# Kernel tuning notes

Measured on AMD Instinct MI355X. Metric: run time of the kernel, lower is better.

The kernel has to match this reference:

```python
"""One inference step of a 1-layer hybrid streaming encoder (Griffin-style parallel branches).

Each layer: RMSNorm -> one combined input projection whose columns are split among
  (a) stick-breaking attention (8 heads x 64, no softmax, no positional encoding, strictly causal per frame)
  (b) short gated convolution mixer (512 channels: y = B * conv3(C * x_in), causal depthwise width 3)
  (c) two per-channel sigmoid branch gates (D_MODEL wide each);
each branch is projected to D_MODEL, merged by its gate, then one output projection; residual add;
RMSNorm -> squared-ReLU MLP (4*D_MODEL); residual add; per-layer input embedding p[i] projected to
D_MODEL and gated by sigmoid of a projection of the RMSNormed residual; residual add. Final RMSNorm.

Inputs:
  x_prompt (BATCH, SEQ, D_MODEL), x_sample (DEC_BATCH, DEC_SEQ, D_MODEL)
  p_prompt (DEPTH, BATCH, SEQ, 256), p_sample (DEPTH, DEC_BATCH, DEC_SEQ, 256)
  cache_k, cache_v (DEPTH, DEC_BATCH, PAST_LEN, N_HEADS, HEAD_DIM)  K/V rows of the cached frames
  cache_conv (DEPTH, DEC_BATCH, CONV_K-1, CONV_WIDTH)              last conv input rows
Output tuple:
  (y_prompt (BATCH, SEQ, D_MODEL),
   y_sample (DEC_BATCH, DEC_SEQ, D_MODEL),
   k_prompt (DEPTH, BATCH, SEQ, N_HEADS, HEAD_DIM), v_prompt (same),
   conv_prompt (DEPTH, BATCH, CONV_K-1, CONV_WIDTH),
   k_sample (DEPTH, DEC_BATCH, DEC_SEQ, N_HEADS, HEAD_DIM), v_sample (same),
   conv_sample (DEPTH, DEC_BATCH, CONV_K-1, CONV_WIDTH))
"""
import math
import jax, jax.numpy as jnp
from jax import lax
import numpy as np

D_MODEL = 1024
BATCH = 4
SEQ = 8192
DEPTH = 1
DEC_BATCH = 32
DEC_SEQ = 32
PAST_LEN = 2048

N_HEADS = 8
HEAD_DIM = 64
SB_WIDTH = N_HEADS * HEAD_DIM
CONV_WIDTH = 512
CONV_K = 3
PLE_DIM = 256
D_FF = 4 * D_MODEL
Q_BLOCK = 128
EPS = 1e-6
SPLITS = tuple(int(s) for s in np.cumsum([SB_WIDTH, SB_WIDTH, SB_WIDTH, CONV_WIDTH, CONV_WIDTH, CONV_WIDTH, D_MODEL]))
N_PROJ = 3 * SB_WIDTH + 3 * CONV_WIDTH + 2 * D_MODEL


def rmsnorm(x, g):
    xf = x.astype(jnp.float32)
    y = xf * lax.rsqrt(jnp.mean(xf * xf, axis=-1, keepdims=True) + EPS)
    return y.astype(x.dtype) * g


def stick_breaking(q, k, v, q_pos, k_pos):
    """q (B,Tq,H,D), k/v (B,Tk,H,D), q_pos (Tq,), k_pos (Tk,). Strictly causal (s < t).
    A[t,s] = beta[t,s] * prod_{s<j<t} (1 - beta[t,j]), in log space."""
    scale = 1.0 / math.sqrt(HEAD_DIM)
    z = jnp.einsum('bqhd,bkhd->bhqk', q.astype(jnp.float32), k.astype(jnp.float32)) * scale
    mask = k_pos[None, :] < q_pos[:, None]
    log_1m = jnp.where(mask, jax.nn.log_sigmoid(-z), 0.0)
    tail = lax.cumsum(log_1m, axis=3, reverse=True) - log_1m
    a = jnp.where(mask, jnp.exp(jax.nn.log_sigmoid(z) + tail), 0.0)
    out = jnp.einsum('bhqk,bkhd->bqhd', a, v.astype(jnp.float32))
    return out.astype(v.dtype)


def sb_prompt(q, k, v):
    """Sweep 128-query blocks over the whole prompt; keys are all prompt frames (masked)."""
    b, t, h, d = q.shape
    nb = t // Q_BLOCK
    qb = q.reshape(b, nb, Q_BLOCK, h, d).swapaxes(0, 1)
    pos = jnp.arange(t, dtype=jnp.int32).reshape(nb, Q_BLOCK)
    kpos = jnp.arange(t, dtype=jnp.int32)
    out = lax.map(lambda a: stick_breaking(a[0], k, v, a[1], kpos), (qb, pos))
    return out.swapaxes(0, 1).reshape(b, t, h, d)


def causal_conv(u, buf, w):
    """Depthwise causal conv of width CONV_K. u (B,T,C), buf (B,CONV_K-1,C), w (CONV_K,C)."""
    t = u.shape[1]
    up = jnp.concatenate([buf, u], axis=1)
    y = sum(w[j] * up[:, j:j + t] for j in range(CONV_K))
    return y, up[:, -(CONV_K - 1):]


def layer(x, p, attend, conv_buf, g_mix, w_in, conv_w, w_attn_out, w_conv_out, w_o,
          g_ffn, w_up, w_down, g_ple, w_ple_gate, w_ple):
    b, t, _ = x.shape
    h = rmsnorm(x, g_mix)
    proj = h @ w_in
    q, k, v, cb, cc, cx, ga, gc = jnp.split(proj, SPLITS, axis=-1)
    q = q.reshape(b, t, N_HEADS, HEAD_DIM)
    k = k.reshape(b, t, N_HEADS, HEAD_DIM)
    v = v.reshape(b, t, N_HEADS, HEAD_DIM)
    y_attn = attend(q, k, v).reshape(b, t, SB_WIDTH) @ w_attn_out
    conv_out, new_buf = causal_conv(cc * cx, conv_buf, conv_w)
    y_conv = (cb * conv_out) @ w_conv_out
    merged = jax.nn.sigmoid(ga) * y_attn + jax.nn.sigmoid(gc) * y_conv
    x = x + merged @ w_o
    f = jnp.square(jax.nn.relu(rmsnorm(x, g_ffn) @ w_up)) @ w_down
    x = x + f
    x = x + jax.nn.sigmoid(rmsnorm(x, g_ple) @ w_ple_gate) * (p @ w_ple)
    return x, k, v, new_buf


def setup_inputs(seed: int = 0) -> dict:
    key = jax.random.key(seed)
    ks = jax.random.split(key, 24)
    f32 = jnp.float32
    n = lambda k, shape, s: jax.random.normal(k, shape, f32) * s
    return {
        "x_prompt": n(ks[0], (BATCH, SEQ, D_MODEL), 1.0),
        "x_sample": n(ks[1], (DEC_BATCH, DEC_SEQ, D_MODEL), 1.0),
        "p_prompt": n(ks[2], (DEPTH, BATCH, SEQ, PLE_DIM), 1.0),
        "p_sample": n(ks[3], (DEPTH, DEC_BATCH, DEC_SEQ, PLE_DIM), 1.0),
        "cache_k": n(ks[4], (DEPTH, DEC_BATCH, PAST_LEN, N_HEADS, HEAD_DIM), 1.0),
        "cache_v": n(ks[5], (DEPTH, DEC_BATCH, PAST_LEN, N_HEADS, HEAD_DIM), 1.0),
        "cache_conv": n(ks[6], (DEPTH, DEC_BATCH, CONV_K - 1, CONV_WIDTH), 1.0),
        "g_mix": 1.0 + n(ks[7], (DEPTH, D_MODEL), 0.02),
        "w_in": n(ks[8], (DEPTH, D_MODEL, N_PROJ), D_MODEL ** -0.5),
        "conv_w": n(ks[9], (DEPTH, CONV_K, CONV_WIDTH), CONV_K ** -0.5),
        "w_attn_out": n(ks[10], (DEPTH, SB_WIDTH, D_MODEL), SB_WIDTH ** -0.5),
        "w_conv_out": n(ks[11], (DEPTH, CONV_WIDTH, D_MODEL), CONV_WIDTH ** -0.5),
        "w_o": n(ks[12], (DEPTH, D_MODEL, D_MODEL), D_MODEL ** -0.5),
        "g_ffn": 1.0 + n(ks[13], (DEPTH, D_MODEL), 0.02),
        "w_up": n(ks[14], (DEPTH, D_MODEL, D_FF), D_MODEL ** -0.5),
        "w_down": n(ks[15], (DEPTH, D_FF, D_MODEL), D_FF ** -0.5),
        "g_ple": 1.0 + n(ks[16], (DEPTH, D_MODEL), 0.02),
        "w_ple_gate": n(ks[17], (DEPTH, D_MODEL, D_MODEL), D_MODEL ** -0.5),
        "w_ple": n(ks[18], (DEPTH, PLE_DIM, D_MODEL), PLE_DIM ** -0.5),
        "g_final": 1.0 + n(ks[19], (D_MODEL,), 0.02),
    }


def reference(x_prompt, x_sample, p_prompt, p_sample, cache_k, cache_v, cache_conv,
              g_mix, w_in, conv_w, w_attn_out, w_conv_out, w_o,
              g_ffn, w_up, w_down, g_ple, w_ple_gate, w_ple, g_final):
    xp, xs = x_prompt, x_sample
    kp_l, vp_l, cp_l, ks_l, vs_l, cs_l = [], [], [], [], [], []
    for i in range(DEPTH):
        w = (g_mix[i], w_in[i], conv_w[i], w_attn_out[i], w_conv_out[i], w_o[i],
             g_ffn[i], w_up[i], w_down[i], g_ple[i], w_ple_gate[i], w_ple[i])
        buf0 = jnp.zeros((xp.shape[0], CONV_K - 1, CONV_WIDTH), xp.dtype)
        xp, kp, vp, cp = layer(xp, p_prompt[i], sb_prompt, buf0, *w)
        ck, cv = cache_k[i], cache_v[i]
        past = ck.shape[1]

        def sb_sample(q, k, v, ck=ck, cv=cv, past=past):
            t = q.shape[1]
            kk = jnp.concatenate([ck, k], axis=1)
            vv = jnp.concatenate([cv, v], axis=1)
            q_pos = past + jnp.arange(t, dtype=jnp.int32)
            k_pos = jnp.arange(past + t, dtype=jnp.int32)
            return stick_breaking(q, kk, vv, q_pos, k_pos)

        xs, ks_, vs_, cs = layer(xs, p_sample[i], sb_sample, cache_conv[i], *w)
        kp_l.append(kp); vp_l.append(vp); cp_l.append(cp)
        ks_l.append(ks_); vs_l.append(vs_); cs_l.append(cs)
    y_prompt = rmsnorm(xp, g_final)
    y_sample = rmsnorm(xs, g_final)
    return (y_prompt, y_sample,
            jnp.stack(kp_l), jnp.stack(vp_l), jnp.stack(cp_l),
            jnp.stack(ks_l), jnp.stack(vs_l), jnp.stack(cs_l))
```

## Files before the change

kernel.hip:

```cpp
#include <hip/hip_runtime.h>
#include <hip/hip_cooperative_groups.h>
#include <cstdio>
#include <cstdint>
namespace cg = cooperative_groups;

#define DI __device__ __forceinline__
typedef unsigned short bf16_t;
typedef short bf16x8 __attribute__((ext_vector_type(8)));
typedef float f32x4 __attribute__((ext_vector_type(4)));
typedef float f32x2 __attribute__((ext_vector_type(2)));
typedef float f32x16 __attribute__((ext_vector_type(16)));
typedef unsigned u32x4 __attribute__((ext_vector_type(4)));
typedef unsigned u32x2 __attribute__((ext_vector_type(2)));
typedef __bf16 bf16v2 __attribute__((ext_vector_type(2)));

constexpr int D = 1024, NPROJ = 5120, MP = 32768, MS = 1024, M = MP + MS, SEQ = 8192, DSEQ = 32, PAST = 2048;
constexpr int NH = 8, HD = 64, SBW = 512, CW = 512, PLE = 256, DFF = 4096, P4W = 4096;
constexpr float EPS = 1e-6f;
constexpr size_t O_Y = 0, O_KP = (size_t)M * D, O_VP = O_KP + (size_t)MP * SBW, O_CP = O_VP + (size_t)MP * SBW,
                 O_KS = O_CP + 4 * 2 * CW, O_VS = O_KS + (size_t)MS * SBW, O_CS = O_VS + (size_t)MS * SBW;
constexpr size_t W_IN = 0, W_AO = W_IN + (size_t)NPROJ * D * 2, W_CO = W_AO + (size_t)D * SBW * 2, W_O = W_CO + (size_t)D * CW * 2,
                 W_UP = W_O + (size_t)D * D * 2, W_DN = W_UP + (size_t)DFF * D * 2, W_PG = W_DN + (size_t)D * DFF * 2,
                 W_PL = W_PG + (size_t)D * D * 2, W_RS0 = W_PL + (size_t)D * PLE * 2, W_SS = W_RS0 + (size_t)M * 4,
                 W_PB = W_SS + (size_t)3 * M * 4, W_RA = W_PB + (size_t)M * PLE * 2, W_RB = W_RA + (size_t)M * D * 2,
// ... 40 lines not shown
  f(acc, brow2, bcol2, wid2 >> 2, wid2 & 3, lane2 & 15, lane2 >> 4);
}
template <class Sched>
DI void gemm_stream(const int ld, const Sched& sch) {
  char* lds = (char*)dyn_lds;
  int tid = threadIdx.x; asm volatile("" : "+v"(tid));
  const int wid = tid >> 6, lane = tid & 63, wr = wid >> 2, wc = wid & 3, fr = lane & 15, fq = lane >> 4;
  const int wbase = __builtin_amdgcn_readfirstlane((tid & ~63) * 16);
  unsigned voff0, voff1;
  { int r_, c_; stage_rc(tid * 16, r_, c_); voff0 = (unsigned)(r_ * ld + c_) * 2u; stage_rc(tid * 16 + 8192, r_, c_); voff1 = (unsigned)(r_ * ld + c_) * 2u; }
  const size_t kstep = (size_t)BK * 2, hstep = (size_t)HALF * ld * 2;
#define SA(b, h) (((b) * 2 + (h)) * (HT * 2))
#define SB(b, h) ((4 + (b) * 2 + (h)) * (HT * 2))
#define STAGE(bufoff, gbase) do { const char* _ub = (gbase); \
    __builtin_amdgcn_global_load_lds((const unsigned*)(_ub + voff0), (unsigned*)(lds + (bufoff) + wbase), 16, 0, 0); \
    __builtin_amdgcn_global_load_lds((const unsigned*)(_ub + voff1), (unsigned*)(lds + (bufoff) + wbase + 8192), 16, 0, 0); } while (0)
#define LDA(dst, b, h) for (int m = 0; m < 4; ++m) for (int k = 0; k < 2; ++k) \
    dst[m][k] = *reinterpret_cast<const bf16x8*>(lds + SA(b, h) + lds_byte(wr * 64 + m * 16 + fr, k * 32 + fq * 8))
#define LDB(dst, b, h) for (int n = 0; n < 2; ++n) for (int k = 0; k < 2; ++k) \
    dst[n][k] = *reinterpret_cast<const bf16x8*>(lds + SB(b, h) + lds_byte(wc * 32 + n * 16 + fr, k * 32 + fq * 8))
#define MMA(ai, bj, At_, Bt_) do { __builtin_amdgcn_s_setprio(1); \
    for (int m = 0; m < 4; ++m) for (int n = 0; n < 2; ++n) for (int k = 0; k < 2; ++k) \
      acc[ai][bj][m][n] = __builtin_amdgcn_mfma_f32_16x16x32_bf16(Bt_[n][k], At_[m][k], acc[ai][bj][m][n], 0, 0, 0); \
    __builtin_amdgcn_s_setprio(0); } while (0)
#define WAIT_V(n) asm volatile("s_waitcnt vmcnt(" #n ")" ::: "memory")
#define WAIT_L(n) asm volatile("s_waitcnt lgkmcnt(" #n ")" ::: "memory")
#define BAR __builtin_amdgcn_s_barrier()
#define SCHED __builtin_amdgcn_sched_barrier(0)
  Item cur, nxt; int ui = 0;
  if (!sch.next(0, cur)) return;
  acc_t acc = {};
  bf16x8 At[4][2], B0[2][2], B1[2][2];
  const char* cA = cur.cA; const char* cB = cur.cB;
  STAGE(SB(0, 0), cB); STAGE(SA(0, 0), cA); STAGE(SB(0, 1), cB + hstep); STAGE(SA(0, 1), cA + hstep);
  if (wr == 1) BAR;
  WAIT_V(4); BAR;
  STAGE(SB(1, 0), cB + kstep); STAGE(SA(1, 0), cA + kstep); STAGE(SB(1, 1), cB + hstep + kstep);
  WAIT_V(6); BAR;
  for (;;) {
    const bool has_next = sch.next(ui + 1, nxt);
    const char* nA = has_next ? nxt.cA : cA; const char* nB = has_next ? nxt.cB : cB;
    const int nt = cur.nt;
    for (int t = 0; t < nt; t += 2) {
      const bool last = (t == nt - 2);
      const char* a1 = cA + (size_t)(t + 1) * kstep;
      const char* a2 = last ? nA : cA + (size_t)(t + 2) * kstep; const char* b2 = last ? nB : cB + (size_t)(t + 2) * kstep;
      const char* a3 = a2 + kstep; const char* b3 = b2 + kstep;
      LDB(B0, 0, 0); SCHED; LDA(At, 0, 0); STAGE(SA(1, 1), a1 + hstep);
      WAIT_L(8); BAR; WAIT_L(0); MMA(0, 0, At, B0); BAR; SCHED;
      LDB(B1, 0, 1); STAGE(SB(0, 0), b2);
      BAR; WAIT_L(0); MMA(0, 1, At, B1); BAR;
      LDA(At, 0, 1); STAGE(SA(0, 0), a2);
      BAR; WAIT_L(0); MMA(1, 0, At, B0); BAR; SCHED;
      STAGE(SB(0, 1), b2 + hstep);
      WAIT_V(6); BAR; MMA(1, 1, At, B1); BAR;
      LDB(B0, 1, 0); SCHED; LDA(At, 1, 0); STAGE(SA(0, 1), a2 + hstep);
      WAIT_L(8); BAR; WAIT_L(0); MMA(0, 0, At, B0); BAR; SCHED;
      LDB(B1, 1, 1); STAGE(SB(1, 0), b3);
      BAR; WAIT_L(0); MMA(0, 1, At, B1); BAR;
      LDA(At, 1, 1); STAGE(SA(1, 0), a3);
      BAR; WAIT_L(0); MMA(1, 0, At, B0); BAR; SCHED;
      STAGE(SB(1, 1), b3 + hstep);
      WAIT_V(6); BAR; MMA(1, 1, At, B1); BAR;
    }
    const bool keep = sch.epi(acc, cur);
    if (!has_next) break;
    if (!keep) {
#pragma unroll
      for (int a_ = 0; a_ < 2; ++a_)
#pragma unroll
        for (int b_ = 0; b_ < 2; ++b_)
#pragma unroll
          for (int m = 0; m < 4; ++m)
#pragma unroll
            for (int n = 0; n < 2; ++n) acc[a_][b_][m][n] = (f32x4){0.f, 0.f, 0.f, 0.f}; }
    cur = nxt; cA = nA; cB = nB; ++ui;
  }
  WAIT_V(0);
  if (wr == 0) BAR;
  BAR;
}
template <class Epi>
struct SchedStd {
  const bf16_t* A; const bf16_t* Bt; int nM, nN, K; Epi e;
  DI bool next(int i, Item& it) const { int pm, pn; if (!tile_order(i, gridDim.x, blockIdx.x, nM, nN, pm, pn)) return false;
    it.brow = pm * BM; it.bcol = pn * BM; it.cA = (const char*)(A + (size_t)it.brow * K); it.cB = (const char*)(Bt + (size_t)it.bcol * K); it.nt = K / BK; it.tag = 0; return true; }
  DI bool epi(acc_t& acc, const Item& it) const { epi_call(acc, it.brow, it.bcol, e); return false; }
};
template <class Epi>
DI void gemm_phase(const bf16_t* A, const bf16_t* Bt, int Mrows, int N, int K, const Epi& epi) {
  const SchedStd<Epi> sch{A, Bt, Mrows / BM, N / BM, K, epi};
  gemm_stream(K, sch);
}

DI void st_bf16x4(bf16_t* p, f32x4 v) { u32x2 u = {pk2(v.x, v.y), pk2(v.z, v.w)}; *(u32x2*)p = u; }
DI f32x4 ld_bf16x4(const bf16_t* p) { u32x2 u = *(const u32x2*)p; f32x4 v = {bflo(u.x), bfhi(u.x), bflo(u.y), bfhi(u.y)}; return v; }

#define EPI_ROWS for (int ai = 0; ai < 2; ++ai) for (int m = 0; m < 4; ++m)
#define EPI_COLS for (int bj = 0; bj < 2; ++bj) for (int n = 0; n < 2; ++n)
#define EPI_BJ for (int bj = 0; bj < 2; ++bj)
#define EPI_ROW (brow + ai * HALF + wr * 64 + m * 16 + fr)
#define EPI_COL (bcol + bj * HALF + wc * 32 + n * 16 + fq * 4)
#define EPI_COL8 (bcol + bj * HALF + wc * 32 + fq * 8)
DI void st_bf16x8(bf16_t* p, f32x4 a, f32x4 b) { u32x4 u = {pk2(a.x, a.y), pk2(a.z, a.w), pk2(b.x, b.y), pk2(b.z, b.w)}; *(u32x4*)p = u; }
DI void unpack8(const u32x4 u, f32x4& a, f32x4& b) { a = (f32x4){bflo(u.x), bfhi(u.x), bflo(u.y), bfhi(u.y)}; b = (f32x4){bflo(u.z), bfhi(u.z), bflo(u.w), bfhi(u.w)}; }

struct EpiIn {
  const float* rs0; bf16_t* proj4; float* out;
  DI void operator()(const acc_t& acc, int brow, int bcol, int wr, int wc, int fr, int fq) const {
    float rr[2][4];
#pragma unroll
    EPI_ROWS rr[ai][m] = rs0[EPI_ROW];
    if (bcol >= 512 && bcol < 1536) {
#pragma unroll
      EPI_ROWS { const int row = EPI_ROW; const float r = rr[ai][m];
#pragma unroll
        EPI_COLS { const int col = EPI_COL; f32x4 v = acc[ai][bj][m][n] * r;
          const int isv = bcol >= 1024; const int c = col - (isv ? 1024 : 512);
          float* dst = (row < MP) ? out + (isv ? O_VP : O_KP) + (size_t)row * SBW + c : out + (isv ? O_VS : O_KS) + (size_t)(row - MP) * SBW + c;
          *(f32x4*)dst = v; } }
    } else if (bcol < 2048) {
      const float sc = (bcol < 512) ? 0.18033688011112042f   : 1.f; const int sh = (bcol < 512) ? 0 : 1024;
#pragma unroll
      EPI_ROWS { const int row = EPI_ROW; const float r = rr[ai][m] * sc;
#pragma unroll
        EPI_BJ { st_bf16x8(proj4 + (size_t)row * P4W + (EPI_COL8 - sh), acc[ai][bj][m][0] * r, acc[ai][bj][m][1] * r); } }
    } else {
      const bool gate = bcol >= 3072; const int t = ((bcol - (gate ? 3072 : 2048)) >> 8) * 128;
#pragma unroll
      EPI_ROWS { const int row = EPI_ROW; const float r = rr[ai][m]; const int ch = t + wc * 32 + fq * 8;
        const f32x4 a0 = acc[ai][0][m][0] * r, a1 = acc[ai][0][m][1] * r, b0 = acc[ai][1][m][0] * r, b1 = acc[ai][1][m][1] * r;
        if (!gate) { st_bf16x8(proj4 + (size_t)row * P4W + 1024 + ch, a0 * b0, a1 * b1); }
        else { f32x4 rho0, rho1, sg0, sg1;
#pragma unroll
          for (int e = 0; e < 4; ++e) {
            { const float ea = __expf(-a0[e]), eb = __expf(-fmaxf(b0[e], -80.f)); sg0[e] = __builtin_amdgcn_rcpf(1.f + eb); rho0[e] = (1.f + eb) * __builtin_amdgcn_rcpf(1.f + ea); }
            { const float ea = __expf(-a1[e]), eb = __expf(-fmaxf(b1[e], -80.f)); sg1[e] = __builtin_amdgcn_rcpf(1.f + eb); rho1[e] = (1.f + eb) * __builtin_amdgcn_rcpf(1.f + ea); } }
          st_bf16x8(proj4 + (size_t)row * P4W + 2048 + ch, rho0, rho1); st_bf16x8(proj4 + (size_t)row * P4W + 3072 + ch, sg0, sg1); } }
    }
  }
};
template <bool FINAL>
struct EpiGate {
  const bf16_t* proj4; int off; bf16_t* merged;
  DI void operator()(acc_t& acc, int brow, int bcol, int wr, int wc, int fr, int fq) const {
    u32x4 g[2][4][2];
#pragma unroll
    EPI_ROWS { const int row = EPI_ROW;
#pragma unroll
      EPI_BJ g[ai][m][bj] = *(const u32x4*)(proj4 + (size_t)row * P4W + off + EPI_COL8); }
#pragma unroll
    EPI_ROWS { const int row = EPI_ROW;
#pragma unroll
      EPI_BJ { f32x4 g0, g1; unpack8(g[ai][m][bj], g0, g1);
        if (FINAL) st_bf16x8(merged + (size_t)row * D + EPI_COL8, acc[ai][bj][m][0] * g0, acc[ai][bj][m][1] * g1);
        else { acc[ai][bj][m][0] *= g0; acc[ai][bj][m][1] *= g1; } } }
  }
};
template <int MODE>
struct EpiRes {
  const float *x_p, *x_s; const bf16_t* resb; bf16_t* outb; float* ss; const float* ssprev; const bf16_t* pe;
  DI void operator()(const acc_t& acc, int brow, int bcol, int wr, int wc, int fr, int fq) const {
#pragma unroll
    for (int ai = 0; ai < 2; ++ai) {
      f32x4 resf[4][2][2]; u32x4 resh[4][2], peh[4][2]; float rr[4];
#pragma unroll
      for (int m = 0; m < 4; ++m) { const int row = EPI_ROW;
        if (MODE == 2) rr[m] = ssprev[row];
#pragma unroll
        EPI_BJ { const int col = EPI_COL8;
          if (MODE == 0) { const float* xp = (row < MP) ? x_p + (size_t)row * D + col : x_s + (size_t)(row - MP) * D + col;
            resf[m][bj][0] = *(const f32x4*)xp; resf[m][bj][1] = *(const f32x4*)(xp + 4); }
          else resh[m][bj] = *(const u32x4*)(resb + (size_t)row * D + col);
          if (MODE == 2) peh[m][bj] = *(const u32x4*)(pe + (size_t)row * D + col); } }
// ... 74 lines not shown
  asm volatile("s_waitcnt lgkmcnt(0)" ::: "memory");
}

#define MFMA32(a, b, c) __builtin_amdgcn_mfma_f32_32x32x16_bf16((a), (b), (c), 0, 0, 0)
DI void attn_load(const float* __restrict__ Kp, const float* __restrict__ Vp, int i, int half, f32x4 (&kr)[8], float (&vr)[32]) {
#pragma unroll
  for (int s = 0; s < 4; ++s) { const f32x4* kp = (const f32x4*)(Kp + (size_t)i * SBW + 16 * s + 8 * half); kr[2 * s] = kp[0]; kr[2 * s + 1] = kp[1]; }
#pragma unroll
  for (int s = 0; s < 2; ++s)
#pragma unroll
    for (int jj = 0; jj < 8; ++jj) { const int key = 16 * s + 8 * (jj >> 2) + 4 * half + (jj & 3);
      vr[(2 * s) * 8 + jj] = Vp[(size_t)key * SBW + i]; vr[(2 * s + 1) * 8 + jj] = Vp[(size_t)key * SBW + 32 + i]; }
}
template <bool DIAG>
DI void attn_weights(const f32x16& sacc, int i, int half, float& C, float (&a)[16]) {
  float be[16], om[16];
#pragma unroll
  for (int r = 0; r < 16; ++r) { const float z = sacc[r];
    const float e = __builtin_amdgcn_exp2f(-fabsf(z)), rc = __builtin_amdgcn_rcpf(1.f + e), er = e * rc;
    float b = (z >= 0.f) ? rc : er, o = (z >= 0.f) ? er : rc;
    if (DIAG) { const int key = (r & 3) + 8 * (r >> 2) + 4 * half; const bool valid = key < i; b = valid ? b : 0.f; o = valid ? o : 1.f; }
    be[r] = b; om[r] = o; }
  float G[4], Pn[4];
#pragma unroll
  for (int g = 0; g < 4; ++g) { G[g] = (om[4 * g] * om[4 * g + 1]) * (om[4 * g + 2] * om[4 * g + 3]); Pn[g] = __shfl_xor(G[g], 32); }
  float run = C;
#pragma unroll
  for (int g = 3; g >= 0; --g) { float t = half ? run : run * Pn[g];
#pragma unroll
    for (int u = 3; u >= 0; --u) { a[4 * g + u] = be[4 * g + u] * t; t *= om[4 * g + u]; }
    run *= G[g] * Pn[g]; }
  C = run;
}
DI void attn_task(const Params& p, const int qb, const int h, int lane) {
  const bf16_t* proj4 = (const bf16_t*)(p.ws + W_RC);
  bf16_t* attn = (bf16_t*)(p.ws + W_RB);
  const int i = lane & 31, half = lane >> 5;
  int qtok0, nblk; const float *k0p, *v0p, *k1p, *v1p;
  if (qb < MP / 32) { const int b = qb >> 8, t0 = (qb & 255) * 32; qtok0 = b * SEQ + t0; nblk = (t0 >> 5) + 1;
    k0p = p.out + O_KP + (size_t)qtok0 * SBW; v0p = p.out + O_VP + (size_t)qtok0 * SBW; k1p = k0p; v1p = v0p; }
  else { const int b = qb - MP / 32; qtok0 = MP + b * DSEQ; nblk = 1 + PAST / 32;
    k0p = p.out + O_KS + (size_t)(b * DSEQ) * SBW; v0p = p.out + O_VS + (size_t)(b * DSEQ) * SBW;
    k1p = p.cache_k + (size_t)(b * PAST + PAST) * SBW; v1p = p.cache_v + (size_t)(b * PAST + PAST) * SBW; }
  k0p += h * HD; v0p += h * HD; k1p += h * HD; v1p += h * HD;
  bf16x8 qf[4];
  { const bf16_t* qp = proj4 + (size_t)(qtok0 + i) * P4W + h * HD + 8 * half;
#pragma unroll
    for (int s = 0; s < 4; ++s) qf[s] = *(const bf16x8*)(qp + 16 * s); }
  f32x16 o0 = {}, o1 = {};
  float C = 1.f;
  f32x4 kr[8]; float vr[32];
  bf16x8 kf[4], vf[4];
#define ATTN_CVT() do { _Pragma("unroll") for (int s = 0; s < 4; ++s) kf[s] = cvt8(kr[2 * s], kr[2 * s + 1]); \
    _Pragma("unroll") for (int q = 0; q < 4; ++q) { u32x4 v = {pk2(vr[8 * q], vr[8 * q + 1]), pk2(vr[8 * q + 2], vr[8 * q + 3]), pk2(vr[8 * q + 4], vr[8 * q + 5]), pk2(vr[8 * q + 6], vr[8 * q + 7])}; \
      vf[q] = __builtin_bit_cast(bf16x8, v); } } while (0)
  attn_load(k0p, v0p, i, half, kr, vr);
  ATTN_CVT();
  for (int it = 0; it < nblk; ++it) {
    { const int itn = (it + 1 < nblk) ? it + 1 : it;
      attn_load(k1p - (size_t)itn * 32 * SBW, v1p - (size_t)itn * 32 * SBW, i, half, kr, vr); }
    __builtin_amdgcn_sched_barrier(0);
    f32x16 sacc = {};
#pragma unroll
    for (int s = 0; s < 4; ++s) sacc = MFMA32(kf[s], qf[s], sacc);
    float a[16];
    if (it == 0) attn_weights<true>(sacc, i, half, C, a); else attn_weights<false>(sacc, i, half, C, a);
#pragma unroll
    for (int s = 0; s < 2; ++s) {
      u32x4 pu = {pk2(a[8 * s], a[8 * s + 1]), pk2(a[8 * s + 2], a[8 * s + 3]), pk2(a[8 * s + 4], a[8 * s + 5]), pk2(a[8 * s + 6], a[8 * s + 7])};
      const bf16x8 pf = __builtin_bit_cast(bf16x8, pu);
      o0 = MFMA32(vf[2 * s], pf, o0);
      o1 = MFMA32(vf[2 * s + 1], pf, o1); }
    if (__all(C == 0.f)) break;
    __builtin_amdgcn_sched_barrier(0);
    ATTN_CVT();
  }
  bf16_t* op = attn + (size_t)(qtok0 + i) * SBW + h * HD + 4 * half;
#pragma unroll
  for (int g = 0; g < 4; ++g) {
    f32x4 a0 = {o0[4 * g], o0[4 * g + 1], o0[4 * g + 2], o0[4 * g + 3]}; st_bf16x4(op + 8 * g, a0);
    f32x4 a1 = {o1[4 * g], o1[4 * g + 1], o1[4 * g + 2], o1[4 * g + 3]}; st_bf16x4(op + 32 + 8 * g, a1); }
}

DI void conv_items(const Params& p) {
  const bf16_t* proj4 = (const bf16_t*)(p.ws + W_RC);
  bf16_t* convg = (bf16_t*)(p.ws + W_RB) + (size_t)M * SBW;
  const int total = (M / 8) * (CW / 8);
  int rank = blockIdx.x, nact = gridDim.x;
  if (gridDim.x == 256) {
    const int c = blockIdx.x; if ((c & 7) == ((c >> 3) & 7)) return;
    rank = c - (8 * (c >> 6) + ((c & 63) + 8) / 9); nact = 256 - 32; }
  for (int idx = rank * blockDim.x + threadIdx.x; idx < total; idx += nact * blockDim.x) {
    const int tok0 = (idx >> 6) * 8, c0 = (idx & 63) * 8;
    int b, t0, T; const float* buf; float* nb;
    if (tok0 < MP) { b = tok0 >> 13; t0 = tok0 & (SEQ - 1); T = SEQ; buf = nullptr; nb = p.out + O_CP + (size_t)b * 2 * CW; }
    else { const int s = tok0 - MP; b = s >> 5; t0 = s & (DSEQ - 1); T = DSEQ; buf = p.cache_conv + (size_t)b * 2 * CW; nb = p.out + O_CS + (size_t)b * 2 * CW; }
    const bf16_t* row = proj4 + (size_t)tok0 * P4W + c0;
    u32x4 ur[10], cr[8];
#pragma unroll
    for (int j = 0; j < 8; ++j) { ur[j + 2] = *(const u32x4*)(row + (size_t)j * P4W + 1024); cr[j] = *(const u32x4*)(row + (size_t)j * P4W + 512); }
    float w0[8], w1[8], w2[8];
#pragma unroll
    for (int e = 0; e < 8; ++e) { w0[e] = p.conv_w[c0 + e]; w1[e] = p.conv_w[CW + c0 + e]; w2[e] = p.conv_w[2 * CW + c0 + e]; }
    float um2[8], um1[8];
    if (t0 > 0) { const u32x4 x2 = *(const u32x4*)(row - 2 * (size_t)P4W + 1024), x1 = *(const u32x4*)(row - (size_t)P4W + 1024);
#pragma unroll
      for (int e = 0; e < 4; ++e) { um2[2 * e] = bflo(x2[e]); um2[2 * e + 1] = bfhi(x2[e]); um1[2 * e] = bflo(x1[e]); um1[2 * e + 1] = bfhi(x1[e]); } }
    else {
#pragma unroll
      for (int e = 0; e < 8; ++e) { um2[e] = buf ? buf[c0 + e] : 0.f; um1[e] = buf ? buf[CW + c0 + e] : 0.f; } }
#pragma unroll
    for (int j = 0; j < 8; ++j) {
      float u0[8], cbv[8], o[8];
#pragma unroll
      for (int e = 0; e < 4; ++e) { u0[2 * e] = bflo(ur[j + 2][e]); u0[2 * e + 1] = bfhi(ur[j + 2][e]); cbv[2 * e] = bflo(cr[j][e]); cbv[2 * e + 1] = bfhi(cr[j][e]); }
#pragma unroll
      for (int e = 0; e < 8; ++e) o[e] = cbv[e] * (w0[e] * um2[e] + w1[e] * um1[e] + w2[e] * u0[e]);
      u32x4 ov = {pk2(o[0], o[1]), pk2(o[2], o[3]), pk2(o[4], o[5]), pk2(o[6], o[7])};
      *(u32x4*)(convg + (size_t)(tok0 + j) * CW + c0) = ov;
      if (t0 + j >= T - 2) { float* d = nb + (size_t)(t0 + j - (T - 2)) * CW + c0;
#pragma unroll
        for (int e = 0; e < 8; ++e) d[e] = u0[e]; }
#pragma unroll
      for (int e = 0; e < 8; ++e) { um2[e] = um1[e]; um1[e] = u0[e]; }
    }
  }
}

#define XB_TMO      128
#define XB_XCNT(j)  (256  + 64 * (j))
#define XB_XSUB(j)  (1280 + 64 * (j))
#define XB_XGEN(j)  (2304 + 64 * (j))
#define XB_TOP      3328
#define XB_TOPGEN   3392
#define XCD_BAR_WORDS 3456
#define XB_SPIN_CAP (1u << 18)
#define LAS __attribute__((address_space(3)))
DI unsigned xb_ld(unsigned* p) { return __hip_atomic_load(p, __ATOMIC_RELAXED, __HIP_MEMORY_SCOPE_AGENT); }
DI unsigned xb_add(unsigned* p, unsigned v) { return __hip_atomic_fetch_add(p, v, __ATOMIC_RELAXED, __HIP_MEMORY_SCOPE_AGENT); }
DI unsigned xb_xcc_id() { return (unsigned)__builtin_amdgcn_s_getreg((3 << 11) | 20) & 0xFu; }
#define XB_SPIN(cond, bar) do { unsigned _sp = 0; while (cond) { __builtin_amdgcn_s_sleep(1); \
    if ((++_sp & 255u) == 0u) { if (xb_ld(&(bar)[XB_TMO])) break; if (_sp > XB_SPIN_CAP) { atomicAdd(&(bar)[XB_TMO], 1u); break; } } } } while (0)
struct XcdBarrier { unsigned* bar; unsigned x; volatile LAS unsigned* st; };
DI XcdBarrier xcd_barrier_post(unsigned* bar, volatile LAS unsigned* st) {
  XcdBarrier b; b.bar = bar; b.x = xb_xcc_id(); b.st = st;
  if (threadIdx.x == 0) (void)xb_add(&bar[XB_XCNT(b.x)], 1u);
  return b;
}
DI void xcd_barrier_complete(unsigned* bar, unsigned x, unsigned& nloc, unsigned& nx) {
  const unsigned G = gridDim.x * gridDim.y * gridDim.z;
  unsigned sum, cnt, mine, sp = 0u;
  for (;;) {
    sum = 0u; cnt = 0u; mine = 0u;
#pragma unroll
    for (unsigned j = 0; j < 16; ++j) { const unsigned c = xb_ld(&bar[XB_XCNT(j)]); sum += c; cnt += (c > 0u) ? 1u : 0u; mine = (j == x) ? c : mine; }
    if (sum == G) break;
    __builtin_amdgcn_s_sleep(1);
    if ((++sp & 255u) == 0u) { if (xb_ld(&bar[XB_TMO])) break; if (sp > XB_SPIN_CAP) { atomicAdd(&bar[XB_TMO], 1u); break; } }
  }
  nloc = mine > 0u ? mine : 1u; nx = cnt > 0u ? cnt : 1u;
}
DI void xcd_barrier(const XcdBarrier& b) {
  asm volatile("s_waitcnt vmcnt(0)" ::: "memory");
  __syncthreads();
  if (threadIdx.x == 0) {
    unsigned* bar = b.bar;
    __builtin_amdgcn_s_waitcnt(0);
    unsigned nloc = b.st[0], nx = b.st[1];
    if (nloc == 0u) { xcd_barrier_complete(bar, b.x, nloc, nx); b.st[0] = nloc; b.st[1] = nx; }
    const unsigned old = xb_add(&bar[XB_XSUB(b.x)], 1u);
    const unsigned gen = old / nloc;
    if (old + 1u == (gen + 1u) * nloc) {
      __builtin_amdgcn_fence(__ATOMIC_RELEASE, "agent");
      asm volatile("s_waitcnt vmcnt(0)" ::: "memory");
      const unsigned og = xb_add(&bar[XB_TOP], 1u);
      const unsigned tg = og / nx;
      if (og + 1u == (tg + 1u) * nx) xb_add(&bar[XB_TOPGEN], 1u);
      else XB_SPIN(xb_ld(&bar[XB_TOPGEN]) == tg, bar);
      __builtin_amdgcn_fence(__ATOMIC_ACQUIRE, "agent");
      xb_add(&bar[XB_XGEN(b.x)], 1u);
      asm volatile("s_waitcnt vmcnt(0)" ::: "memory");
    } else {
      XB_SPIN(xb_ld(&bar[XB_XGEN(b.x)]) == gen, bar);
      __builtin_amdgcn_fence(__ATOMIC_ACQUIRE, "agent");
      asm volatile("s_waitcnt vmcnt(0)" ::: "memory");
    }
  }
  __syncthreads();
}

struct SchedPe {
  const bf16_t* pb; const bf16_t* wPlT; int q, nidle; EpiPe e;
  DI bool next(int i, Item& it) const { const int t = q + i * nidle; if (q < 0 || t >= (M / BM) * (D / BM)) return false;
    it.brow = (t >> 2) * BM; it.bcol = (t & 3) * BM; it.cA = (const char*)(pb + (size_t)it.brow * PLE); it.cB = (const char*)(wPlT + (size_t)it.bcol * PLE); it.nt = PLE / BK; it.tag = 0; return true; }
  DI bool epi(acc_t& acc, const Item& it) const { epi_call(acc, it.brow, it.bcol, e); return false; }
};
struct SchedP3 {
  const bf16_t *attn, *convg, *wAoT, *wCoT; const bf16_t* proj4; bf16_t* merged;
  DI bool next(int i, Item& it) const { int pm, pn; if (!tile_order(i >> 1, gridDim.x, blockIdx.x, M / BM, D / BM, pm, pn)) return false;
    it.brow = pm * BM; it.bcol = pn * BM; it.tag = i & 1; it.nt = SBW / BK;
    it.cA = (const char*)(((i & 1) ? convg : attn) + (size_t)it.brow * SBW); it.cB = (const char*)(((i & 1) ? wCoT : wAoT) + (size_t)it.bcol * SBW); return true; }
  DI bool epi(acc_t& acc, const Item& it) const {
    if (it.tag == 0) { const EpiGate<false> e{proj4, 2048, nullptr}; epi_call(acc, it.brow, it.bcol, e); return true; }
    const EpiGate<true> e{proj4, 3072, merged}; epi_call(acc, it.brow, it.bcol, e); return false; }
};
struct SchedP6 {
  const bf16_t *u, *wDnT; float* part; EpiRes<1> e;
  DI bool next(int i, Item& it) const { const int G = gridDim.x, c = blockIdx.x; int pm, pn;
    if (tile_order(i, G, c, MP / BM, D / BM, pm, pn)) { it.brow = pm * BM; it.bcol = pn * BM; it.nt = DFF / BK; it.tag = 0;
      it.cA = (const char*)(u + (size_t)it.brow * DFF); it.cB = (const char*)(wDnT + (size_t)it.bcol * DFF); return true; }
    const int ntl = (MP / BM) * (D / BM), nmine = (c < ntl) ? (ntl - c + G - 1) / G : 0, j = c + (i - nmine) * G;
    if (j >= (MS / BM) * (D / BM) * 4) return false;
    const int kq = j & 3; it.brow = (j >> 4) * BM; it.bcol = ((j >> 2) & 3) * BM; it.nt = DFF / 4 / BK; it.tag = 1 + kq;
    it.cA = (const char*)(u + (size_t)(MP + it.brow) * DFF + kq * (DFF / 4)); it.cB = (const char*)(wDnT + (size_t)it.bcol * DFF + kq * (DFF / 4)); return true; }
  DI bool epi(acc_t& acc, const Item& it) const {
    if (it.tag == 0) { epi_call(acc, it.brow, it.bcol, e); return false; }
    const EpiPartial ep{part + (size_t)(it.tag - 1) * MS * D}; epi_call(acc, it.brow, it.bcol, ep); return false; }
};

struct SchedP7 {
  const bf16_t *x2b, *wPgT; float* part; EpiRes<2> e;
  DI bool next(int i, Item& it) const { const int G = gridDim.x, c = blockIdx.x; int pm, pn;
    if (tile_order(i, G, c, MP / BM, D / BM, pm, pn)) { it.brow = pm * BM; it.bcol = pn * BM; it.nt = D / BK; it.tag = 0;
      it.cA = (const char*)(x2b + (size_t)it.brow * D); it.cB = (const char*)(wPgT + (size_t)it.bcol * D); return true; }
    const int ntl = (MP / BM) * (D / BM), nmine = (c < ntl) ? (ntl - c + G - 1) / G : 0, j = c + (i - nmine) * G;
    if (j >= (MS / BM) * (D / BM) * 4) return false;
    const int kq = j & 3; it.brow = (j >> 4) * BM; it.bcol = ((j >> 2) & 3) * BM; it.nt = D / 4 / BK; it.tag = 1 + kq;
    it.cA = (const char*)(x2b + (size_t)(MP + it.brow) * D + kq * (D / 4)); it.cB = (const char*)(wPgT + (size_t)it.bcol * D + kq * (D / 4)); return true; }
  DI bool epi(acc_t& acc, const Item& it) const {
    if (it.tag == 0) { epi_call(acc, it.brow, it.bcol, e); return false; }
    const EpiPartial ep{part + (size_t)(it.tag - 1) * MS * D}; epi_call(acc, it.brow, it.bcol, ep); return false; }
};

__global__ void __launch_bounds__(512, 2) fwd_megakernel(Params p) {
  cg::grid_group grid = cg::this_grid();
  const int NGW = gridDim.x * 8, NT = gridDim.x * blockDim.x;
#define PHASE_IDS int tid_ = threadIdx.x; asm volatile("" : "+v"(tid_)); const int lane = tid_ & 63, wave = tid_ >> 6, gw = blockIdx.x * 8 + wave, gtid = blockIdx.x * 512 + tid_; (void)lane; (void)wave; (void)gw; (void)gtid;
  unsigned char* ws = p.ws;
  bf16_t *wInT = (bf16_t*)(ws + W_IN), *wAoT = (bf16_t*)(ws + W_AO), *wCoT = (bf16_t*)(ws + W_CO), *wOT = (bf16_t*)(ws + W_O),
         *wUpT = (bf16_t*)(ws + W_UP), *wDnT = (bf16_t*)(ws + W_DN), *wPgT = (bf16_t*)(ws + W_PG), *wPlT = (bf16_t*)(ws + W_PL);
  float* rs0 = (float*)(ws + W_RS0); float* ss = (float*)(ws + W_SS);
  bf16_t* PE = (bf16_t*)(ws + W_PE);
  bf16_t *pb = (bf16_t*)(ws + W_PB), *RA = (bf16_t*)(ws + W_RA), *RB = (bf16_t*)(ws + W_RB), *RC = (bf16_t*)(ws + W_RC);
  float* y = p.out + O_Y;
  constexpr int I0 = (D / 64) * (NPROJ / 32), I1 = (SBW / 64) * (D / 32), I2 = I1, I3 = (D / 64) * (D / 32), I4 = (D / 64) * (DFF / 32),
                  I5 = (DFF / 64) * (D / 32), I6 = I3, I7 = (PLE / 64) * (D / 32), NI = I0 + I1 + I2 + I3 + I4 + I5 + I6 + I7;
  __shared__ uint4 xb_words;
  if (threadIdx.x == 0) xb_words = make_uint4(0u, 0u, 0u, 0u);
  __syncthreads();
  const XcdBarrier xb = xcd_barrier_post((unsigned*)(ws + W_BAR), (volatile LAS unsigned*)&xb_words);

  {
    PHASE_IDS
    float* scr = (float*)dyn_lds + wave * (64 * 33);
    for (int it = gw; it < I0 + I1 + I2 + I7; it += NGW) {
      int r = it;
      if (r < I0) { transpose_item<true>(p.w_in, p.g_mix, D, NPROJ, wInT, scr, r, lane); continue; } r -= I0;
      if (r < I1) { transpose_item<false>(p.w_ao, nullptr, SBW, D, wAoT, scr, r, lane); continue; } r -= I1;
      if (r < I2) { transpose_item<false>(p.w_co, nullptr, CW, D, wCoT, scr, r, lane); continue; } r -= I2;
      transpose_item<false>(p.w_pl, nullptr, PLE, D, wPlT, scr, r, lane);
    }
    for (int row0 = gw * 4; row0 < M; row0 += NGW * 4) {
      f32x4 v[4][4];
#pragma unroll
      for (int q = 0; q < 4; ++q) { const int row = row0 + q;
        const float* xr = (row < MP) ? p.x_p + (size_t)row * D : p.x_s + (size_t)(row - MP) * D;
        const f32x4* x4 = (const f32x4*)xr + lane;
#pragma unroll
        for (int j = 0; j < 4; ++j) v[q][j] = x4[64 * j]; }
#pragma unroll
      for (int q = 0; q < 4; ++q) { const int row = row0 + q; float sq = 0.f;
#pragma unroll
        for (int j = 0; j < 4; ++j) sq += (v[q][j].x * v[q][j].x + v[q][j].y * v[q][j].y) + (v[q][j].z * v[q][j].z + v[q][j].w * v[q][j].w);
        sq = wave_sum(sq);
        if (lane == 0) rs0[row] = rsqrtf(sq * (1.f / D) + EPS);
        u32x2* o8 = (u32x2*)(RA + (size_t)row * D) + lane;
#pragma unroll
        for (int j = 0; j < 4; ++j) { u32x2 o = {pk2(v[q][j].x, v[q][j].y), pk2(v[q][j].z, v[q][j].w)}; o8[64 * j] = o; } }
    }
    for (int idx0 = gtid; idx0 < M * PLE / 4; idx0 += NT * 4) {
      f32x4 v[4];
#pragma unroll
      for (int q = 0; q < 4; ++q) { const int idx = idx0 + q * NT; if (idx < M * PLE / 4) { const size_t e = (size_t)idx * 4;
          v[q] = *(const f32x4*)((e < (size_t)MP * PLE) ? p.p_p + e : p.p_s + (e - (size_t)MP * PLE)); } }
#pragma unroll
      for (int q = 0; q < 4; ++q) { const int idx = idx0 + q * NT; if (idx < M * PLE / 4) st_bf16x4(pb + (size_t)idx * 4, v[q]); }
    }
    for (int idx = gtid; idx < 3 * M; idx += NT) ss[idx] = 0.f;
  }
  if (p.ws == nullptr) grid.sync();
  xcd_barrier(xb);
  { EpiIn e{rs0, RC, p.out}; gemm_phase(RA, wInT, M, NPROJ, D, e); }
  { const int G = gridDim.x, ntl = (M / BM) * (NPROJ / BM), rem = ntl % G, c = blockIdx.x;
    const int nidle = (rem == 0) ? G : G - rem, q = (rem == 0) ? c : c - rem;
    const SchedPe sp{pb, wPlT, q, nidle, EpiPe{PE}}; gemm_stream(PLE, sp); }
  xcd_barrier(xb);
  { PHASE_IDS
    constexpr int NU = (MP / 32 / 8) * NH;
    const int upb = (NU + gridDim.x - 1) / gridDim.x;
    for (int j = 0; j < upb; ++j) { const int u = blockIdx.x * upb + j; if (u >= NU) break;
      const int bh = u >> 5, g = u & 31; attn_task(p, (bh >> 3) * (SEQ / 32) + g * 8 + wave, bh & 7, lane); }
    for (int sb = 0; sb < MS / DSEQ; ++sb) if ((sb * 8 + (sb & 7)) % gridDim.x == blockIdx.x) attn_task(p, MP / 32 + sb, wave, lane); }
  conv_items(p);
  xcd_barrier(xb);
  {
    const int nM = M / BM, nN = D / BM;
    { const SchedP3 s3{RB, RB + (size_t)M * SBW, wAoT, wCoT, RC, RA}; gemm_stream(SBW, s3); }
    { const int G = gridDim.x, rem = (nM * nN) % G, c = blockIdx.x; const int nidle = (rem == 0) ? G : G - rem, q = (rem == 0) ? c : c - rem;
      if (q >= 0) { PHASE_IDS
        float* scr = (float*)dyn_lds + wave * (64 * 33);
        for (int it = q * 8 + wave; it < I3 + I4; it += nidle * 8) {
          if (it < I3) transpose_item<false>(p.w_o, nullptr, D, D, wOT, scr, it, lane);
          else transpose_item<false>(p.w_up, p.g_ffn, D, DFF, wUpT, scr, it - I3, lane); } } }
  }
  xcd_barrier(xb);
  { EpiRes<0> e{p.x_p, p.x_s, nullptr, RB, ss, nullptr, nullptr}; gemm_phase(RA, wOT, M, D, D, e); }
  xcd_barrier(xb);
  { EpiUp e{ss, RC}; gemm_phase(RB, wUpT, M, DFF, D, e); }
  { const int G = gridDim.x, rem = ((M / BM) * (DFF / BM)) % G, c = blockIdx.x; const int nidle = (rem == 0) ? G : G - rem, q = (rem == 0) ? c : c - rem;
    if (q >= 0) { PHASE_IDS
      float* scr = (float*)dyn_lds + wave * (64 * 33);
      for (int it = q * 8 + wave; it < I5 + I6; it += nidle * 8) {
        if (it < I5) transpose_item<false>(p.w_dn, nullptr, DFF, D, wDnT, scr, it, lane);
        else transpose_item<false>(p.w_pg, p.g_ple, D, D, wPgT, scr, it - I5, lane); } } }
  xcd_barrier(xb);
  { const SchedP6 s6{RC, wDnT, (float*)(ws + W_PB), EpiRes<1>{nullptr, nullptr, RB, RA, ss + M, nullptr, nullptr}}; gemm_stream(DFF, s6); }
  xcd_barrier(xb);
  { PHASE_IDS
    const float* part = (const float*)(ws + W_PB);
    for (int r = gw; r < MS; r += NGW) { const int row = MP + r; float sq = 0.f;
#pragma unroll
      for (int j = 0; j < 4; ++j) { const int col = j * 256 + lane * 4;
        f32x4 v = ld_bf16x4(RB + (size_t)row * D + col);
#pragma unroll
        for (int kq = 0; kq < 4; ++kq) v += *(const f32x4*)(part + ((size_t)kq * MS + r) * D + col);
        st_bf16x4(RA + (size_t)row * D + col, v); sq += (v.x * v.x + v.y * v.y) + (v.z * v.z + v.w * v.w); }
      sq = wave_sum(sq);
      if (lane == 0) ss[M + row] = sq; } }
  xcd_barrier(xb);
  { const SchedP7 s7{RA, wPgT, (float*)(ws + W_PB), EpiRes<2>{nullptr, nullptr, RA, RC, ss + 2 * M, ss + M, PE}}; gemm_stream(D, s7); }
  xcd_barrier(xb);
  { PHASE_IDS
  for (int idx0 = gtid; idx0 < MP * (D / 8); idx0 += NT * 4) {
    u32x4 xv[4]; float rv[4];
#pragma unroll
    for (int q = 0; q < 4; ++q) { const int idx = idx0 + q * NT; if (idx < MP * (D / 8)) { const int row = idx >> 7, c = (idx & 127) * 8;
        xv[q] = *(const u32x4*)(RC + (size_t)row * D + c); rv[q] = ss[2 * M + row]; } }
#pragma unroll
    for (int q = 0; q < 4; ++q) { const int idx = idx0 + q * NT; if (idx < MP * (D / 8)) { const int row = idx >> 7, c = (idx & 127) * 8;
        const float r = rsqrtf(rv[q] * (1.f / D) + EPS); f32x4 a0, a1; unpack8(xv[q], a0, a1);
        const f32x4 g0 = *(const f32x4*)(p.g_final + c), g1 = *(const f32x4*)(p.g_final + c + 4);
        *(f32x4*)(y + (size_t)row * D + c) = a0 * r * g0; *(f32x4*)(y + (size_t)row * D + c + 4) = a1 * r * g1; } }
  }
  { const float* part = (const float*)(ws + W_PB);
    for (int r = NGW - 1 - gw; r < MS; r += NGW) { const int row = MP + r; const float r2 = rsqrtf(ss[M + row] * (1.f / D) + EPS);
      f32x4 x3[4]; float sq = 0.f;
#pragma unroll
      for (int j = 0; j < 4; ++j) { const int col = j * 256 + lane * 4;
        f32x4 gsum = *(const f32x4*)(part + (size_t)r * D + col);
#pragma unroll
        for (int kq = 1; kq < 4; ++kq) gsum += *(const f32x4*)(part + ((size_t)kq * MS + r) * D + col);
        const f32x4 x2 = ld_bf16x4(RA + (size_t)row * D + col), pe4 = ld_bf16x4(PE + (size_t)row * D + col);
        gsum = gsum * r2;
        const f32x4 sg = {sigmoidf_(gsum.x), sigmoidf_(gsum.y), sigmoidf_(gsum.z), sigmoidf_(gsum.w)};
        x3[j] = x2 + sg * pe4; sq += (x3[j].x * x3[j].x + x3[j].y * x3[j].y) + (x3[j].z * x3[j].z + x3[j].w * x3[j].w); }
      sq = wave_sum(sq); const float r3 = rsqrtf(sq * (1.f / D) + EPS);
#pragma unroll
      for (int j = 0; j < 4; ++j) { const int col = j * 256 + lane * 4; const f32x4 g = *(const f32x4*)(p.g_final + col);
        *(f32x4*)(y + (size_t)row * D + col) = x3[j] * r3 * g; } } }
  }
}

extern "C" void kernel_launch(void* const* d_in, const int* in_sizes, int n_in, void* d_out, int out_size, void* d_ws, size_t ws_size, hipStream_t stream) {
  static int grid_blocks = 0;
  if (grid_blocks == 0) {
    if (ws_size < W_END) { fprintf(stderr, "kernel_launch: workspace too small (%zu < %zu)\n", ws_size, (size_t)W_END); grid_blocks = -1; return; }
    int dev = 0, cus = 0, per_cu = 0;
    hipGetDevice(&dev);
    hipDeviceGetAttribute(&cus, hipDeviceAttributeMultiprocessorCount, dev);
    hipFuncSetAttribute((const void*)fwd_megakernel, hipFuncAttributeMaxDynamicSharedMemorySize, SHM_B);
    hipOccupancyMaxActiveBlocksPerMultiprocessor(&per_cu, (const void*)fwd_megakernel, 512, SHM_B);
    if (per_cu < 1) { fprintf(stderr, "kernel_launch: occupancy query says %d blocks/CU\n", per_cu); per_cu = 1; }
    grid_blocks = cus;
  }
  if (grid_blocks < 0) return;
  Params p{};
  p.x_p = (const float*)d_in[0]; p.x_s = (const float*)d_in[1]; p.p_p = (const float*)d_in[2]; p.p_s = (const float*)d_in[3];
  p.cache_k = (const float*)d_in[4]; p.cache_v = (const float*)d_in[5]; p.cache_conv = (const float*)d_in[6];
  p.g_mix = (const float*)d_in[7]; p.w_in = (const float*)d_in[8]; p.conv_w = (const float*)d_in[9]; p.w_ao = (const float*)d_in[10];
  p.w_co = (const float*)d_in[11]; p.w_o = (const float*)d_in[12]; p.g_ffn = (const float*)d_in[13]; p.w_up = (const float*)d_in[14];
  p.w_dn = (const float*)d_in[15]; p.g_ple = (const float*)d_in[16]; p.w_pg = (const float*)d_in[17]; p.w_pl = (const float*)d_in[18];
  p.g_final = (const float*)d_in[19];
  p.out = (float*)d_out; p.ws = (unsigned char*)d_ws;
  (void)hipMemsetAsync((unsigned char*)d_ws + W_BAR, 0, XCD_BAR_WORDS * 4, stream);
  void* args[] = {&p};
  hipError_t e = hipLaunchCooperativeKernel((const void*)fwd_megakernel, dim3(grid_blocks), dim3(512), args, SHM_B, stream);
  if (e != hipSuccess) fprintf(stderr, "cooperative launch failed: %s (grid %d)\n", hipGetErrorString(e), grid_blocks);
}
```

Measured before the change: 1.476 ms.

## Run decode-token merge and output GEMMs in a 32-block team during attention

With a 256-block grid, 32 blocks handle the decode-sample attention and conv items. A 16-block subset of them then runs the branch-merge GEMM and the output-projection GEMM for the sample rows, synchronising through a local team barrier. The other 224 blocks run prompt attention and conv, and the spare team blocks transpose w_up. The w_o transpose moves into the first transpose phase, and the global merge and output phases shrink to prompt rows only. This takes the decode tail off the critical path and overlaps it with prompt attention. The cost is extra spin barriers, a scratch buffer aliased into the output tensor, and a more uneven work split.

```diff
diff --git a/kernel.hip b/kernel.hip
--- a/kernel.hip
+++ b/kernel.hip
@@ -146,14 +146,14 @@
 }
 template <class Epi>
 struct SchedStd {
-  const bf16_t* A; const bf16_t* Bt; int nM, nN, K; Epi e;
+  const bf16_t* A; const bf16_t* Bt; int nM, nN, K; Epi e; const bf16_t* A2; int msplit;
   DI bool next(int i, Item& it) const { int pm, pn; if (!tile_order(i, gridDim.x, blockIdx.x, nM, nN, pm, pn)) return false;
-    it.brow = pm * BM; it.bcol = pn * BM; it.cA = (const char*)(A + (size_t)it.brow * K); it.cB = (const char*)(Bt + (size_t)it.bcol * K); it.nt = K / BK; it.tag = 0; return true; }
+    it.brow = pm * BM; it.bcol = pn * BM; it.cA = (const char*)((it.brow < msplit ? A : A2) + (size_t)it.brow * K); it.cB = (const char*)(Bt + (size_t)it.bcol * K); it.nt = K / BK; it.tag = 0; return true; }
   DI bool epi(acc_t& acc, const Item& it) const { epi_call(acc, it.brow, it.bcol, e); return false; }
 };
 template <class Epi>
-DI void gemm_phase(const bf16_t* A, const bf16_t* Bt, int Mrows, int N, int K, const Epi& epi) {
-  const SchedStd<Epi> sch{A, Bt, Mrows / BM, N / BM, K, epi};
+DI void gemm_phase(const bf16_t* A, const bf16_t* Bt, int Mrows, int N, int K, const Epi& epi, const bf16_t* A2 = nullptr, int msplit = 1 << 30) {
+  const SchedStd<Epi> sch{A, Bt, Mrows / BM, N / BM, K, epi, A2, msplit};
   gemm_stream(K, sch);
 }
 
@@ -394,15 +394,10 @@
     f32x4 a1 = {o1[4 * g], o1[4 * g + 1], o1[4 * g + 2], o1[4 * g + 3]}; st_bf16x4(op + 32 + 8 * g, a1); }
 }
 
-DI void conv_items(const Params& p) {
+DI void conv_range(const Params& p, const int idx_begin, const int idx_end, const int start, const int stride) {
   const bf16_t* proj4 = (const bf16_t*)(p.ws + W_RC);
   bf16_t* convg = (bf16_t*)(p.ws + W_RB) + (size_t)M * SBW;
-  const int total = (M / 8) * (CW / 8);
-  int rank = blockIdx.x, nact = gridDim.x;
-  if (gridDim.x == 256) {
-    const int c = blockIdx.x; if ((c & 7) == ((c >> 3) & 7)) return;
-    rank = c - (8 * (c >> 6) + ((c & 63) + 8) / 9); nact = 256 - 32; }
-  for (int idx = rank * blockDim.x + threadIdx.x; idx < total; idx += nact * blockDim.x) {
+  for (int idx = idx_begin + start; idx < idx_end; idx += stride) {
     const int tok0 = (idx >> 6) * 8, c0 = (idx & 63) * 8;
     int b, t0, T; const float* buf; float* nb;
     if (tok0 < MP) { b = tok0 >> 13; t0 = tok0 & (SEQ - 1); T = SEQ; buf = nullptr; nb = p.out + O_CP + (size_t)b * 2 * CW; }
@@ -509,13 +504,37 @@
 };
 struct SchedP3 {
   const bf16_t *attn, *convg, *wAoT, *wCoT; const bf16_t* proj4; bf16_t* merged;
-  DI bool next(int i, Item& it) const { int pm, pn; if (!tile_order(i >> 1, gridDim.x, blockIdx.x, M / BM, D / BM, pm, pn)) return false;
+  int nM, fixed_pm, fixed_pn;
+  DI bool next(int i, Item& it) const { int pm, pn;
+    if (fixed_pm >= 0) { if (i >= 2) return false; pm = fixed_pm; pn = fixed_pn; }
+    else if (!tile_order(i >> 1, gridDim.x, blockIdx.x, nM, D / BM, pm, pn)) return false;
     it.brow = pm * BM; it.bcol = pn * BM; it.tag = i & 1; it.nt = SBW / BK;
     it.cA = (const char*)(((i & 1) ? convg : attn) + (size_t)it.brow * SBW); it.cB = (const char*)(((i & 1) ? wCoT : wAoT) + (size_t)it.bcol * SBW); return true; }
   DI bool epi(acc_t& acc, const Item& it) const {
     if (it.tag == 0) { const EpiGate<false> e{proj4, 2048, nullptr}; epi_call(acc, it.brow, it.bcol, e); return true; }
     const EpiGate<true> e{proj4, 3072, merged}; epi_call(acc, it.brow, it.bcol, e); return false; }
 };
+DI unsigned xb_ld(unsigned* p); DI unsigned xb_add(unsigned* p, unsigned v);
+template <class Epi>
+struct SchedOne {
+  const bf16_t* A; const bf16_t* Bt; int K, brow, bcol; Epi e;
+  DI bool next(int i, Item& it) const { if (i != 0) return false; it.brow = brow; it.bcol = bcol; it.nt = K / BK; it.tag = 0;
+    it.cA = (const char*)(A + (size_t)brow * K); it.cB = (const char*)(Bt + (size_t)bcol * K); return true; }
+  DI bool epi(acc_t& acc, const Item& it) const { epi_call(acc, it.brow, it.bcol, e); return false; }
+};
+DI void team_barrier(unsigned* ctr, const unsigned target) {
+  asm volatile("s_waitcnt vmcnt(0)" ::: "memory");
+  __syncthreads();
+  if (threadIdx.x == 0) {
+    __builtin_amdgcn_fence(__ATOMIC_RELEASE, "agent");
+    asm volatile("s_waitcnt vmcnt(0)" ::: "memory");
+    (void)xb_add(ctr, 1u);
+    unsigned sp = 0u; while (xb_ld(ctr) < target) { __builtin_amdgcn_s_sleep(1); if (++sp > (1u << 22)) break; }
+    __builtin_amdgcn_fence(__ATOMIC_ACQUIRE, "agent");
+    asm volatile("s_waitcnt vmcnt(0)" ::: "memory");
+  }
+  __syncthreads();
+}
 struct SchedP6 {
   const bf16_t *u, *wDnT; float* part; EpiRes<1> e;
   DI bool next(int i, Item& it) const { const int G = gridDim.x, c = blockIdx.x; int pm, pn;
@@ -565,12 +584,13 @@
   {
     PHASE_IDS
     float* scr = (float*)dyn_lds + wave * (64 * 33);
-    for (int it = gw; it < I0 + I1 + I2 + I7; it += NGW) {
+    for (int it = gw; it < I0 + I1 + I2 + I7 + I3; it += NGW) {
       int r = it;
       if (r < I0) { transpose_item<true>(p.w_in, p.g_mix, D, NPROJ, wInT, scr, r, lane); continue; } r -= I0;
       if (r < I1) { transpose_item<false>(p.w_ao, nullptr, SBW, D, wAoT, scr, r, lane); continue; } r -= I1;
       if (r < I2) { transpose_item<false>(p.w_co, nullptr, CW, D, wCoT, scr, r, lane); continue; } r -= I2;
-      transpose_item<false>(p.w_pl, nullptr, PLE, D, wPlT, scr, r, lane);
+      if (r < I7) { transpose_item<false>(p.w_pl, nullptr, PLE, D, wPlT, scr, r, lane); continue; } r -= I7;
+      transpose_item<false>(p.w_o, nullptr, D, D, wOT, scr, r, lane);
     }
     for (int row0 = gw * 4; row0 < M; row0 += NGW * 4) {
       f32x4 v[4][4];
@@ -607,28 +627,53 @@
     const int nidle = (rem == 0) ? G : G - rem, q = (rem == 0) ? c : c - rem;
     const SchedPe sp{pb, wPlT, q, nidle, EpiPe{PE}}; gemm_stream(PLE, sp); }
   xcd_barrier(xb);
+  const bool team = (gridDim.x == 256);
+  bf16_t* x1b_sv = team ? (bf16_t*)y - (size_t)MP * D : RB;
   { PHASE_IDS
     constexpr int NU = (MP / 32 / 8) * NH;
-    const int upb = (NU + gridDim.x - 1) / gridDim.x;
-    for (int j = 0; j < upb; ++j) { const int u = blockIdx.x * upb + j; if (u >= NU) break;
-      const int bh = u >> 5, g = u & 31; attn_task(p, (bh >> 3) * (SEQ / 32) + g * 8 + wave, bh & 7, lane); }
-    for (int sb = 0; sb < MS / DSEQ; ++sb) if ((sb * 8 + (sb & 7)) % gridDim.x == blockIdx.x) attn_task(p, MP / 32 + sb, wave, lane); }
-  conv_items(p);
+    constexpr int CI_P = (MP / 8) * (CW / 8), CI_ALL = (M / 8) * (CW / 8);
+    if (!team) {
+      const int upb = (NU + gridDim.x - 1) / gridDim.x;
+      for (int j = 0; j < upb; ++j) { const int u = blockIdx.x * upb + j; if (u >= NU) break;
+        const int bh = u >> 5, g = u & 31; attn_task(p, (bh >> 3) * (SEQ / 32) + g * 8 + wave, bh & 7, lane); }
+      for (int sb = 0; sb < MS / DSEQ; ++sb) if (sb % gridDim.x == blockIdx.x) attn_task(p, MP / 32 + sb, wave, lane);
+      conv_range(p, 0, CI_ALL, gtid, NT);
+    } else if (blockIdx.x >= 32) {
+      const int cb = blockIdx.x - 32;
+      const int u0 = cb * 4 + (cb < 128 ? cb : 128), nu = 4 + (cb < 128 ? 1 : 0);
+      for (int j = 0; j < nu; ++j) { const int u = u0 + j; const int bh = u >> 5, g = u & 31; attn_task(p, (bh >> 3) * (SEQ / 32) + g * 8 + wave, bh & 7, lane); }
+      if (cb >= 128) conv_range(p, 0, CI_P, (cb - 128) * 512 + tid_, 96 * 512);
+    } else {
+      unsigned* tctr = (unsigned*)(ws + W_BAR);
+      const int c = blockIdx.x;
+      attn_task(p, MP / 32 + c, wave, lane);
+      if (c < 16) conv_range(p, CI_P, CI_ALL, c * 512 + tid_, 16 * 512);
+      team_barrier(tctr, 32u);
+      if (c < 16) {
+        const int pm = MP / BM + (c >> 2), pn = c & 3;
+        { const SchedP3 s3{RB, RB + (size_t)M * SBW, wAoT, wCoT, RC, RA, 0, pm, pn}; gemm_stream(SBW, s3); }
+        team_barrier(tctr + 64, 16u);
+        { const SchedOne<EpiRes<0>> s4{RA, wOT, D, pm * BM, pn * BM, EpiRes<0>{p.x_p, p.x_s, nullptr, x1b_sv, ss, nullptr, nullptr}}; gemm_stream(D, s4); }
+      } else {
+        PHASE_IDS
+        float* scr = (float*)dyn_lds + wave * (64 * 33);
+        for (int it = (c - 16) * 8 + wave; it < I4; it += 16 * 8) transpose_item<false>(p.w_up, p.g_ffn, D, DFF, wUpT, scr, it, lane);
+      }
+    }
+  }
   xcd_barrier(xb);
   {
-    const int nM = M / BM, nN = D / BM;
-    { const SchedP3 s3{RB, RB + (size_t)M * SBW, wAoT, wCoT, RC, RA}; gemm_stream(SBW, s3); }
-    { const int G = gridDim.x, rem = (nM * nN) % G, c = blockIdx.x; const int nidle = (rem == 0) ? G : G - rem, q = (rem == 0) ? c : c - rem;
+    const int nM = team ? MP / BM : M / BM, nN = D / BM;
+    { const SchedP3 s3{RB, RB + (size_t)M * SBW, wAoT, wCoT, RC, RA, nM, -1, 0}; gemm_stream(SBW, s3); }
+    if (!team) { const int G = gridDim.x, rem = (nM * nN) % G, c = blockIdx.x; const int nidle = (rem == 0) ? G : G - rem, q = (rem == 0) ? c : c - rem;
       if (q >= 0) { PHASE_IDS
         float* scr = (float*)dyn_lds + wave * (64 * 33);
-        for (int it = q * 8 + wave; it < I3 + I4; it += nidle * 8) {
-          if (it < I3) transpose_item<false>(p.w_o, nullptr, D, D, wOT, scr, it, lane);
-          else transpose_item<false>(p.w_up, p.g_ffn, D, DFF, wUpT, scr, it - I3, lane); } } }
-  }
-  xcd_barrier(xb);
-  { EpiRes<0> e{p.x_p, p.x_s, nullptr, RB, ss, nullptr, nullptr}; gemm_phase(RA, wOT, M, D, D, e); }
-  xcd_barrier(xb);
-  { EpiUp e{ss, RC}; gemm_phase(RB, wUpT, M, DFF, D, e); }
+        for (int it = q * 8 + wave; it < I4; it += nidle * 8) transpose_item<false>(p.w_up, p.g_ffn, D, DFF, wUpT, scr, it, lane); } }
+  }
+  xcd_barrier(xb);
+  { EpiRes<0> e{p.x_p, p.x_s, nullptr, RB, ss, nullptr, nullptr}; gemm_phase(RA, wOT, team ? MP : M, D, D, e); }
+  xcd_barrier(xb);
+  { EpiUp e{ss, RC}; gemm_phase(RB, wUpT, M, DFF, D, e, x1b_sv, MP); }
   { const int G = gridDim.x, rem = ((M / BM) * (DFF / BM)) % G, c = blockIdx.x; const int nidle = (rem == 0) ? G : G - rem, q = (rem == 0) ? c : c - rem;
     if (q >= 0) { PHASE_IDS
       float* scr = (float*)dyn_lds + wave * (64 * 33);
@@ -643,7 +688,7 @@
     for (int r = gw; r < MS; r += NGW) { const int row = MP + r; float sq = 0.f;
 #pragma unroll
       for (int j = 0; j < 4; ++j) { const int col = j * 256 + lane * 4;
-        f32x4 v = ld_bf16x4(RB + (size_t)row * D + col);
+        f32x4 v = ld_bf16x4(x1b_sv + (size_t)row * D + col);
 #pragma unroll
         for (int kq = 0; kq < 4; ++kq) v += *(const f32x4*)(part + ((size_t)kq * MS + r) * D + col);
         st_bf16x4(RA + (size_t)row * D + col, v); sq += (v.x * v.x + v.y * v.y) + (v.z * v.z + v.w * v.w); }
```

Result: faster. 1.413 ms (-4.3%).
